# Optimization experiments

Hardware: AMD Instinct MI355X
Metric: run time of the kernel (lower is better)

The kernel has to match this reference:

```python
import jax
import jax.numpy as jnp
from jax import lax

D_MODEL = 2048
BATCH = 8
SEQ = 4096
DEPTH = 2

CTX_LEN = 256
GRID_W = 64
N_MOD = 9
D_FF = 5632
FFN_RES_WEIGHT = 0.5
EPS = 1e-6
POS_THETA = 10000.0
CHUNK = 64

D_GLA = D_MODEL // 2
GLA_HEADS = 4
GLA_DK = D_GLA // (2 * GLA_HEADS)
GLA_DV = D_GLA // GLA_HEADS
GLA_LOWRANK = 16
GLA_TAU = 16.0
GLA_LOG_DECAY_MIN = -1.0
D_RG = D_MODEL // 2
RG_BLOCKS = 8
RG_BLOCK = D_RG // RG_BLOCKS
RG_C = 8.0
CONV_W = 4
CONV_LEFT = 2
D_ML = D_MODEL
ML_HEADS = 8
ML_DV = D_ML // ML_HEADS
ML_DK = ML_DV // 2

AB_SIZES = (GLA_HEADS * GLA_DK, GLA_HEADS * GLA_DK, D_GLA, D_GLA, 2 * GLA_LOWRANK, D_RG, D_RG)
ML_SIZES = (ML_HEADS * ML_DK, ML_HEADS * ML_DK, D_ML, D_ML, 4 * ML_HEADS)
AB_COLS = sum(AB_SIZES)
ML_COLS = sum(ML_SIZES)
N_EVEN = (DEPTH + 1) // 2
N_ODD = DEPTH // 2


def rmsnorm(x, g):
    x32 = x.astype(jnp.float32)
    y = x32 * lax.rsqrt(jnp.mean(x32 * x32, axis=-1, keepdims=True) + EPS)
    return (y * g.astype(jnp.float32)).astype(x.dtype)


def modulate(h, g, shift, scale):
    return rmsnorm(h, g) * (1.0 + scale) + shift


def add_residual(h, y, g, gate, weight):
    return h + weight * gate * rmsnorm(y, g)


def swiglu(u, w_in, w_out):
    a, b = jnp.split(u @ w_in, 2, axis=-1)
    return (jax.nn.silu(a) * b) @ w_out


def ffn_sub(h, mod, ng, w_in, w_out, slot):
    u = modulate(h, ng[2 * slot], mod[:, :, 3 * slot], mod[:, :, 3 * slot + 1])
    return add_residual(h, swiglu(u, w_in, w_out), ng[2 * slot + 1], mod[:, :, 3 * slot + 2], FFN_RES_WEIGHT)


def split_cols(t, sizes):
    idx = []
    acc = 0
    for s in sizes[:-1]:
        acc += s
        idx.append(acc)
    return jnp.split(t, idx, axis=-1)


def to_heads(t, n_heads):
    b, l, _ = t.shape
    return t.reshape(b, l, n_heads, -1).transpose(0, 2, 1, 3)


def from_heads(t):
    b, h, l, d = t.shape
    return t.transpose(0, 2, 1, 3).reshape(b, l, h * d)


def to_chunks(t):
    n = t.shape[2] // CHUNK
    return jnp.moveaxis(t.reshape(t.shape[:2] + (n, CHUNK) + t.shape[3:]), 2, 0)


def from_chunks(t):
    t = jnp.moveaxis(t, 0, 2)
    return t.reshape(t.shape[:2] + (-1,) + t.shape[4:])


def pos_embed_2d(rows, dtype):
    row = jnp.repeat(jnp.arange(rows), GRID_W)
    col = jnp.tile(jnp.arange(GRID_W), rows)
    n_freq = D_MODEL // 4
    omega = POS_THETA ** (-jnp.arange(n_freq, dtype=jnp.float32) / n_freq)

    def enc(p):
        ang = p.astype(jnp.float32)[:, None] * omega[None, :]
        return jnp.concatenate([jnp.sin(ang), jnp.cos(ang)], axis=-1)

    return jnp.concatenate([enc(row), enc(col)], axis=-1).astype(dtype)


def dwconv_centred(t, w, b):
    l = t.shape[1]
    tp = jnp.pad(t, ((0, 0), (CONV_LEFT, CONV_W - 1 - CONV_LEFT), (0, 0)))
    y = b
    for tap in range(CONV_W):
        y = y + tp[:, tap:tap + l] * w[tap]
    return y


def blockdiag(t, w):
    b, l, _ = t.shape
    return jnp.einsum('blnc,ncd->blnd', t.reshape(b, l, RG_BLOCKS, RG_BLOCK), w).reshape(b, l, -1)


def lin_combine(left, right):
    a_l, b_l = left
    a_r, b_r = right
    return a_l * a_r, a_r * b_l + b_r


def rglru_dir(xb, w_a, b_a, w_i, b_i, lam, h0):
    f32 = jnp.float32
    r = jax.nn.sigmoid(blockdiag(xb, w_a.astype(f32)) + b_a.astype(f32))
    i = jax.nn.sigmoid(blockdiag(xb, w_i.astype(f32)) + b_i.astype(f32))
    log_a = -RG_C * r * jax.nn.softplus(-lam.astype(f32))
    a = jnp.exp(log_a)
    bx = jnp.sqrt(-jnp.expm1(2.0 * log_a)) * (i * xb)
    bx = bx.at[:, 0].add(a[:, 0] * h0)
    _, h = lax.associative_scan(lin_combine, (a, bx), axis=1)
    return h


def gla_scan(q, k, v, log_a, s0, readout):
    tril = jnp.tril(jnp.ones((CHUNK, CHUNK), dtype=bool))

    def body(s, inp):
        qc, kc, vc, lc = inp
        b = jnp.cumsum(lc, axis=2)
        b_last = b[:, :, -1:, :]
        s_new = jnp.exp(b_last[:, :, 0, :, None]) * s + jnp.einsum('bhjd,bhjv->bhdv', kc * jnp.exp(b_last - b), vc)
        if not readout:
            return s_new, None
        b_ref = b[:, :, CHUNK // 2:CHUNK // 2 + 1, :]
        scores = jnp.einsum('bhid,bhjd->bhij', qc * jnp.exp(b - b_ref), kc * jnp.exp(b_ref - b))
        scores = jnp.where(tril, scores, 0.0)
        o = jnp.einsum('bhij,bhjv->bhiv', scores, vc) + jnp.einsum('bhid,bhdv->bhiv', qc * jnp.exp(b), s)
        return s_new, o

    s_fin, o = lax.scan(body, s0, (to_chunks(q), to_chunks(k), to_chunks(v), to_chunks(log_a)))
    if not readout:
        return None, s_fin
    return from_chunks(o), s_fin


def mlstm_scan(q, k, v, i_pre, log_f, state, readout):
    tril = jnp.tril(jnp.ones((CHUNK, CHUNK), dtype=bool))

    def body(carry, inp):
        cm, nm, mm = carry
        qc, kc, vc, ic, fc = inp
        b = jnp.cumsum(fc, axis=-1)
        b_last = b[..., -1]
        g = b_last[..., None] - b + ic
        m_new = jnp.maximum(b_last + mm, jnp.max(g, axis=-1))
        wk = jnp.exp(g - m_new[..., None])
        decay = jnp.exp(b_last + mm - m_new)
        c_new = decay[..., None, None] * cm + jnp.einsum('bhj,bhjd,bhjv->bhdv', wk, kc, vc)
        n_new = decay[..., None] * nm + jnp.einsum('bhj,bhjd->bhd', wk, kc)
        if not readout:
            return (c_new, n_new, m_new), None
        d_log = jnp.where(tril, b[..., :, None] - b[..., None, :] + ic[..., None, :], -jnp.inf)
        inter = b + mm[..., None]
        m_row = jnp.maximum(inter, jnp.max(d_log, axis=-1))
        w_intra = jnp.exp(d_log - m_row[..., None])
        w_inter = jnp.exp(inter - m_row)
        s = jnp.einsum('bhid,bhjd->bhij', qc, kc) * w_intra
        num = jnp.einsum('bhij,bhjv->bhiv', s, vc) + w_inter[..., None] * jnp.einsum('bhid,bhdv->bhiv', qc, cm)
        den = jnp.sum(s, axis=-1) + w_inter * jnp.einsum('bhid,bhd->bhi', qc, nm)
        h = num / jnp.maximum(jnp.abs(den), jnp.exp(-m_row))[..., None]
        return (c_new, n_new, m_new), h

    st_fin, h = lax.scan(body, state, (to_chunks(q), to_chunks(k), to_chunks(v), to_chunks(i_pre), to_chunks(log_f)))
    if not readout:
        return None, st_fin
    return from_chunks(h), st_fin


def mixer_ab(u, state, w_in, w_alpha2, b_alpha, gla_g, conv_w, conv_b, w_a, b_a, w_i, b_i, lam, w_out, readout):
    f32 = jnp.float32
    s_f0, s_b0, r_f0, r_b0 = state
    q, k, v, g, lr, xr, gr = split_cols(u @ w_in, AB_SIZES)
    qh = to_heads(q.astype(f32), GLA_HEADS) * GLA_DK ** -0.5
    kh = to_heads(k.astype(f32), GLA_HEADS)
    vh = to_heads(v.astype(f32), GLA_HEADS)
    lr_f, lr_b = jnp.split(lr.astype(f32), 2, axis=-1)

    def log_decay(lr_d, d):
        z = lr_d @ w_alpha2[d].astype(f32) + b_alpha[d].astype(f32)
        return to_heads(jnp.maximum(jax.nn.log_sigmoid(z) / GLA_TAU, GLA_LOG_DECAY_MIN), GLA_HEADS)

    o_f, s_f = gla_scan(qh, kh, vh, log_decay(lr_f, 0), s_f0, readout)
    o_b, s_b = gla_scan(jnp.flip(qh, 2), jnp.flip(kh, 2), jnp.flip(vh, 2), jnp.flip(log_decay(lr_b, 1), 2), s_b0, readout)
    xb = dwconv_centred(xr, conv_w, conv_b).astype(f32)
    h_f = rglru_dir(xb, w_a[0], b_a[0], w_i[0], b_i[0], lam[0], r_f0)
    h_b = jnp.flip(rglru_dir(jnp.flip(xb, 1), w_a[1], b_a[1], w_i[1], b_i[1], lam[1], r_b0), 1)
    new_state = (s_f, s_b, h_f[:, -1], h_b[:, 0])
    if not readout:
        return None, new_state
    o = rmsnorm(o_f + jnp.flip(o_b, 2), gla_g)
    y_gla = from_heads(o).astype(u.dtype) * jax.nn.silu(g)
    y_rg = (h_f + h_b).astype(u.dtype) * jax.nn.gelu(gr)
    return jnp.concatenate([y_gla, y_rg], axis=-1) @ w_out, new_state


def mixer_c(u, state, w_in, b_gates, norm_g_h, w_out, readout):
    f32 = jnp.float32
    st_f0, st_b0 = state
    q, k, v, o, gates = split_cols(u @ w_in, ML_SIZES)
    gates = jnp.transpose(gates.astype(f32) + b_gates.astype(f32), (0, 2, 1))
    i_f, f_f, i_b, f_b = jnp.split(gates, 4, axis=1)
    qh = to_heads(q.astype(f32), ML_HEADS) * ML_DK ** -0.5
    kh = to_heads(k.astype(f32), ML_HEADS)
    vh = to_heads(v.astype(f32), ML_HEADS)
    h_f, st_f = mlstm_scan(qh, kh, vh, i_f, jax.nn.log_sigmoid(f_f), st_f0, readout)
    h_b, st_b = mlstm_scan(jnp.flip(qh, 2), jnp.flip(kh, 2), jnp.flip(vh, 2), jnp.flip(i_b, 2),
                           jnp.flip(jax.nn.log_sigmoid(f_b), 2), st_b0, readout)
    if not readout:
        return None, (st_f, st_b)
    h = rmsnorm(h_f + jnp.flip(h_b, 2), norm_g_h)
    return (jax.nn.sigmoid(o) * from_heads(h).astype(u.dtype)) @ w_out, (st_f, st_b)


def setup_inputs(seed: int = 0) -> dict:
    key = jax.random.key(seed)
    ks = jax.random.split(key, 32)
    f32 = jnp.float32

    def nrm(k, shape, scale):
        return scale * jax.random.normal(k, shape, f32)

    s = jax.random.uniform(ks[20], (N_EVEN, 2, D_RG), f32, 0.9, 0.999) ** (1.0 / RG_C)
    rg_lambda = jnp.log(s) - jnp.log1p(-s)
    ml_b_gates = jnp.concatenate([
        nrm(ks[24], (N_ODD, ML_HEADS), 0.1), 3.0 + nrm(ks[25], (N_ODD, ML_HEADS), 0.5),
        nrm(ks[26], (N_ODD, ML_HEADS), 0.1), 3.0 + nrm(ks[27], (N_ODD, ML_HEADS), 0.5)], axis=-1)
    return {
        "x": nrm(ks[0], (BATCH, SEQ, D_MODEL), 1.0),
        "c": nrm(ks[1], (BATCH, D_MODEL), 1.0),
# ... rest of the reference not shown
```

## Files before the change

kernel.hip:

```cpp
#include <hip/hip_runtime.h>
#include <cstdio>
#include <cstdint>
__device__ __forceinline__ int fresh_tid() { int t = threadIdx.x; asm volatile("" : "+v"(t)); return t; }
namespace pg8 {
#define PG8_LAS __attribute__((address_space(3)))
typedef unsigned short bf16_t;
typedef short bf16x8 __attribute__((ext_vector_type(8)));
typedef float f32x4 __attribute__((ext_vector_type(4)));
typedef unsigned u32x4 __attribute__((ext_vector_type(4)));
constexpr int BM = 256, BK = 64, HALF = 128, HTB = HALF * BK * 2  , STAGE_BYTES = 8 * HTB, NXCD = 8, WGM = 8;

__host__ __device__ __forceinline__ int lds_byte(int r, int c) { const int st = (r >> 4) * 2 + (c >> 5), rr = r & 15, cc = c & 31, ob = rr * 64 + cc * 2; return st * 1024 + (ob ^ (((ob >> 9) & 1) << 5)); }
__host__ __device__ __forceinline__ void stage_rc(int b, int& R, int& C) { const int st = b / 1024, sb = b % 1024, swz = sb ^ (((sb >> 9) & 1) << 5); R = (st >> 1) * 16 + swz / 64; C = (st & 1) * 32 + (swz % 64) / 2; }
__host__ __device__ __forceinline__ int perm32(int rho) { const int n = rho >> 4, i = rho & 15; return 8 * (i >> 2) + 4 * n + (i & 3); }

struct Unit { int pm, pn, pk, koff, nt; };
struct Gemm { const bf16_t* A; const bf16_t* Bt; int M, N, K; };

struct StaticOrder {
    int nM, nN, nwg, G, c, nt, pm0, nx;
    __host__ __device__ void init(int M, int N, int G_, int c_, int K_ = 0, int pm0_ = 0, int nx_ = NXCD) { nM = M / BM; nN = N / BM; nwg = nM * nN; G = G_; c = c_; nt = K_ / BK; pm0 = pm0_; nx = nx_; }
    __host__ __device__ bool next(int i, Unit& u) const {
        const long L = (long)i * G + c; if (L >= nwg) return false;
        int wgid = (int)L; { const int q = nwg / nx, r = nwg % nx, xcd = wgid % nx, off = wgid / nx; wgid = (xcd < r ? xcd * (q + 1) : r * (q + 1) + (xcd - r) * q) + off; }
// ... 356 lines not shown
    int G, wg, NGW;
    int grp;
    float* out; unsigned char* ws;
    const Args& A;
};
__device__ __forceinline__ bf16* gU(const Frame& F) { return (bf16*)(F.ws + WS_U + (size_t)F.grp * U_G); }
__device__ __forceinline__ bf16* gY(const Frame& F) { return (bf16*)(F.ws + WS_Y + (size_t)F.grp * Y_G); }
__device__ __forceinline__ bf16* gBIG(const Frame& F) { return (bf16*)(F.ws + WS_BIG + (size_t)F.grp * BIG_G); }
__device__ __forceinline__ float* gYC(const Frame& F) { return (float*)(F.ws + WS_Y + (size_t)F.grp * Y_G + YC_OFF); }
__device__ __forceinline__ float* gGATES(const Frame& F) { return (float*)(F.ws + WS_GATES + (size_t)F.grp * GATES_G); }
enum { I_X = 0, I_C, I_CTX, I_CCTX, I_WMOD, I_BMOD, I_NORMG, I_F1WI, I_F1WO, I_F2WI, I_F2WO, I_ABWI, I_WALPHA2, I_BALPHA, I_GLANG, I_CONVW, I_CONVB, I_RGWA, I_RGBA, I_RGWI, I_RGBI, I_LAM, I_ABWO, I_MLWI, I_MLBG, I_MLNG, I_MLWO };

__device__ __forceinline__ void pre_mod(Frame& F) {
    const int tid_ = fresh_tid(); const int lane_ = tid_ & 63, wave_ = __builtin_amdgcn_readfirstlane(tid_ >> 6), gw_ = F.wg * NWAVES + wave_; (void)lane_; (void)gw_;
    LAS float* sc = (LAS float*)F.lds;
    LAS float* red = (LAS float*)(F.lds + 9 * 2048 * 4);
    for (int i = tid_; i < 9 * 2048; i += 512) { const int bb = i >> 11, k = i & 2047; const float v = bb < 8 ? F.A.in[I_C][bb * 2048 + k] : F.A.in[I_CCTX][k]; sc[i] = v * (1.0f / (1.0f + expf(-v))); }
    __syncthreads();
    float* MOD = (float*)(F.ws + WS_MOD);
    const int q = tid_ & 15, kg = tid_ >> 4;
    for (int item = F.wg; item < 2 * 288; item += F.G) {
        const int layer = item / 288, col0 = (item % 288) * 64;
        const float* wp = F.A.in[I_WMOD] + ((size_t)layer * 2048 + (size_t)kg * 64) * 18432 + col0 + 4 * q;
        f32x4 acc[9];
#pragma unroll
        for (int bb = 0; bb < 9; ++bb) acc[bb] = (f32x4){0.f, 0.f, 0.f, 0.f};
#pragma unroll 4
        for (int kk = 0; kk < 64; ++kk) {
            const f32x4 w = *(const f32x4*)(wp + (size_t)kk * 18432);
#pragma unroll
            for (int bb = 0; bb < 9; ++bb) acc[bb] += w * sc[bb * 2048 + kg * 64 + kk];
        }
#pragma unroll
        for (int bb = 0; bb < 9; ++bb)
#pragma unroll
            for (int e = 0; e < 4; ++e) { float v = acc[bb][e]; v += __shfl_xor(v, 16); v += __shfl_xor(v, 32); acc[bb][e] = v; }
        __syncthreads();
        if (lane_ < 16) {
#pragma unroll
            for (int bb = 0; bb < 9; ++bb) *(LAS f32x4*)(red + (wave_ * 9 + bb) * 64 + 4 * q) = acc[bb];
        }
        __syncthreads();
        for (int t = tid_; t < 9 * 64; t += 512) { const int bb = t >> 6, ci = t & 63; float s = F.A.in[I_BMOD][layer * 18432 + col0 + ci];
#pragma unroll
            for (int w = 0; w < 8; ++w) s += red[(w * 9 + bb) * 64 + ci];
            MOD[((size_t)layer * 9 + bb) * 18432 + col0 + ci] = s; }
    }
    __syncthreads();
}
__device__ __forceinline__ void pre_pe(Frame& F) {
    const int tid_ = fresh_tid(); const int lane_ = tid_ & 63, wave_ = __builtin_amdgcn_readfirstlane(tid_ >> 6), gw_ = F.wg * NWAVES + wave_; (void)lane_; (void)gw_;
    float* PE = (float*)(F.ws + WS_PE);
    for (int i = F.wg * 512 + tid_; i < 64 * 512; i += F.G * 512) {
        const int p = i >> 9, f = i & 511;
        const float om = (float)exp2(-(double)f * (13.287712379549449 / 512.0));
        const float angf = (float)p * om; const double x = (double)angf;
        const double kf = rint(x * 0.6366197723675814);
        double r = fma(-kf, 1.5707963267948966, x); r = fma(-kf, 6.123233995736766e-17, r);
        const int k = ((int)kf) & 3; const double r2 = r * r;
        const double sp = r * (1.0 + r2 * (-1.0 / 6.0 + r2 * (1.0 / 120.0 + r2 * (-1.0 / 5040.0 + r2 * (1.0 / 362880.0 + r2 * (-1.0 / 39916800.0 + r2 * (1.0 / 6227020800.0)))))));
        const double cp = 1.0 + r2 * (-0.5 + r2 * (1.0 / 24.0 + r2 * (-1.0 / 720.0 + r2 * (1.0 / 40320.0 + r2 * (-1.0 / 3628800.0 + r2 * (1.0 / 479001600.0))))));
        const double s = (k == 0) ? sp : (k == 1) ? cp : (k == 2) ? -sp : -cp;
        const double c = (k == 0) ? cp : (k == 1) ? -sp : (k == 2) ? -cp : sp;
        PE[p * 1024 + f] = (float)s; PE[p * 1024 + 512 + f] = (float)c;
    }
}
template <int MAP> __device__ __forceinline__ int cvt_row(int n) {
    if (MAP == 1) return n < DFF ? ((n >> 7) << 8) + (n & 127) : (((n - DFF) >> 7) << 8) + 128 + ((n - DFF) & 127);
    if (MAP == 2) return n < 3072 ? n : (n < 3104 ? n + 2048 : n - 32);
    return n;
}
template <int MAP> __device__ __forceinline__ void cvt_item(const float* W, int K, int N, bf16* WT, LAS float* scr, int item, int lane) {
    const int nblk = N / 32, kb = item / nblk, nb = item % nblk, k0 = 64 * kb, n0 = 32 * nb;
#pragma unroll 8
    for (int i = 0; i < 32; ++i) { const int kk = 2 * i + (lane >> 5); scr[kk * 33 + (lane & 31)] = W[(size_t)(k0 + kk) * N + n0 + (lane & 31)]; }
    LDS_WAIT(); asm volatile("" ::: "memory");
    const int c = lane & 7;
#pragma unroll
    for (int j = 0; j < 4; ++j) { const int n = (lane >> 3) + 8 * j; const LAS float* s = scr + (8 * c) * 33 + n;
        u32x4 o; o.x = pk2(s[0 * 33], s[1 * 33]); o.y = pk2(s[2 * 33], s[3 * 33]); o.z = pk2(s[4 * 33], s[5 * 33]); o.w = pk2(s[6 * 33], s[7 * 33]);
        *(u32x4*)(WT + (size_t)cvt_row<MAP>(n0 + n) * K + k0 + 8 * c) = o; }
    LDS_WAIT(); asm volatile("" ::: "memory");
}
template <int LAYER> __device__ __forceinline__ void cvt_layer(Frame& F) {
    const int tid_ = fresh_tid(); const int lane_ = tid_ & 63, wave_ = __builtin_amdgcn_readfirstlane(tid_ >> 6), gw_ = F.wg * NWAVES + wave_; (void)lane_; (void)gw_;
    LAS float* scr = (LAS float*)(F.lds + wave_ * 16384);
    constexpr int I0 = 32 * 352, I1 = 88 * 64, I4 = LAYER == 0 ? 32 * 161 : 32 * 193, I5 = 32 * 64, I6 = LAYER == 0 ? 256 : 0;
    constexpr int NITEMS = 2 * I0 + 2 * I1 + I4 + I5 + I6;
    const float* f1i = F.A.in[I_F1WI] + (size_t)LAYER * D * 2 * DFF; const float* f1o = F.A.in[I_F1WO] + (size_t)LAYER * DFF * D;
    const float* f2i = F.A.in[I_F2WI] + (size_t)LAYER * D * 2 * DFF; const float* f2o = F.A.in[I_F2WO] + (size_t)LAYER * DFF * D;
    for (int it = gw_; it < NITEMS; it += F.NGW) {
        int r = it;
        if (r < I0) { cvt_item<1>(f1i, D, 2 * DFF, (bf16*)(F.ws + WS_W + LAYER * W_LAYER + W_F1I), scr, r, lane_); continue; } r -= I0;
        if (r < I1) { cvt_item<0>(f1o, DFF, D, (bf16*)(F.ws + WS_W + LAYER * W_LAYER + W_F1O), scr, r, lane_); continue; } r -= I1;
        if (r < I0) { cvt_item<1>(f2i, D, 2 * DFF, (bf16*)(F.ws + WS_W + LAYER * W_LAYER + W_F2I), scr, r, lane_); continue; } r -= I0;
        if (r < I1) { cvt_item<0>(f2o, DFF, D, (bf16*)(F.ws + WS_W + LAYER * W_LAYER + W_F2O), scr, r, lane_); continue; } r -= I1;
        if (r < I4) { if (LAYER == 0) cvt_item<2>(F.A.in[I_ABWI], D, 5152, (bf16*)(F.ws + WS_W + LAYER * W_LAYER + W_MI), scr, r, lane_); else cvt_item<0>(F.A.in[I_MLWI], D, 6176, (bf16*)(F.ws + WS_W + LAYER * W_LAYER + W_MI), scr, r, lane_); continue; } r -= I4;
        if (r < I5) { cvt_item<0>(LAYER == 0 ? F.A.in[I_ABWO] : F.A.in[I_MLWO], D, D, (bf16*)(F.ws + WS_W + LAYER * W_LAYER + W_MO), scr, r, lane_); continue; } r -= I5;
        if (LAYER == 0) { const int mi = r >> 3, sub = r & 7, dir = mi >> 4, mat = (mi >> 3) & 1, n = mi & 7;
            const float* src = (mat ? F.A.in[I_RGWI] : F.A.in[I_RGWA]) + (size_t)(dir * 8 + n) * 128 * 128;
            cvt_item<0>(src, 128, 128, (bf16*)(F.ws + WS_WRG) + (size_t)mi * 128 * 128, scr, sub, lane_); }
    }
    constexpr int PR0 = LAYER == 0 ? 5152 : 6176, PR1 = LAYER == 0 ? NP0 : NP1;
    u32x4* z = (u32x4*)((bf16*)(F.ws + WS_W + LAYER * W_LAYER + W_MI) + (size_t)PR0 * D);
    for (int i = F.wg * 512 + tid_; i < (PR1 - PR0) * D / 8; i += F.G * 512) z[i] = (u32x4){0u, 0u, 0u, 0u};
}

__device__ __forceinline__ float* hrow(Frame& F, int r) { return r < MC ? (float*)(F.ws + WS_HCTX) + (size_t)(r + F.grp * MC) * D : F.out + (size_t)((r - MC) + F.grp * MLAT) * D; }
template <bool INIT, bool HAS_Y, bool HAS_U>
__device__ __forceinline__ void nrm_rows(Frame& F, int row_lo, int row_hi, float wgt, const float* gpost, const float* mod_g, int gate_slot,
                                         const float* gpre, const float* mod_u, int shift_slot, int scale_slot) {
    const int tid_ = fresh_tid(); const int lane_ = tid_ & 63, wave_ = __builtin_amdgcn_readfirstlane(tid_ >> 6);
    constexpr int R = 8;
    const bf16* Yb = gY(F); bf16* U = gU(F); const float* PE = (const float*)(F.ws + WS_PE);
    LAS float* PS = (LAS float*)F.lds;
    const int col = 256 * wave_ + 4 * lane_;
    const int nblk = (row_hi - row_lo) / R;
    int cur_bb = -1;
    f32x4 gp = (f32x4){0.f, 0.f, 0.f, 0.f}, gt = gp, gn = gp, sh = gp, sc = gp;
    if (HAS_Y) gp = *(const f32x4*)(gpost + col);
    if (HAS_U) gn = *(const f32x4*)(gpre + col);
    __syncthreads();
    for (int blk = F.wg; blk < nblk; blk += F.G) {
        const int r0 = row_lo + blk * R;
        const int bb = r0 < MC ? 8 : F.grp * NBG + ((r0 - MC) >> 12);
        if (bb != cur_bb) { cur_bb = bb;
            if (HAS_Y) gt = *(const f32x4*)(mod_g + ((size_t)bb * 9 + gate_slot) * D + col);
            if (HAS_U) { sh = *(const f32x4*)(mod_u + ((size_t)bb * 9 + shift_slot) * D + col); sc = *(const f32x4*)(mod_u + ((size_t)bb * 9 + scale_slot) * D + col) + 1.0f; } }
        f32x4 hv[R];
#pragma unroll
        for (int i = 0; i < R; ++i) { const int r = r0 + i;
            if (INIT) {
                if (r < MC) hv[i] = *(const f32x4*)(F.A.in[I_CTX] + (size_t)(r + F.grp * MC) * D + col);
                else { const int t = (r - MC) & (SEQ - 1), prow = t >> 6, pcol = t & 63;
                    const f32x4 xv = *(const f32x4*)(F.A.in[I_X] + (size_t)((r - MC) + F.grp * MLAT) * D + col);
                    const f32x4 pv = col < 1024 ? *(const f32x4*)(PE + prow * 1024 + col) : *(const f32x4*)(PE + pcol * 1024 + col - 1024);
                    hv[i] = xv + pv; }
            } else hv[i] = *(const f32x4*)(hrow(F, r) + col);
        }
        if (HAS_Y) {
            f32x4 yv[R];
#pragma unroll
            for (int i = 0; i < R; ++i) {
                if (r0 < MC) { const float* yc = gYC(F) + (size_t)(r0 + i) * D + col;
                    f32x4 s = *(const f32x4*)yc;
#pragma unroll
                    for (int k = 1; k < KSPLIT; ++k) s = s + *(const f32x4*)(yc + (size_t)k * MC * D);
                    yv[i] = s; }
                else { const u32x2 w = *(const u32x2*)(Yb + (size_t)(r0 + i) * D + col); yv[i] = (f32x4){bflo(w.x), bfhi(w.x), bflo(w.y), bfhi(w.y)}; } }
#pragma unroll
            for (int i = 0; i < R; ++i) { const float ss = wave_sum((yv[i].x * yv[i].x + yv[i].y * yv[i].y) + (yv[i].z * yv[i].z + yv[i].w * yv[i].w)); if (lane_ == 0) PS[i * 8 + wave_] = ss; }
            asm volatile("s_waitcnt lgkmcnt(0)" ::: "memory"); __builtin_amdgcn_s_barrier(); asm volatile("" ::: "memory");
#pragma unroll
            for (int i = 0; i < R; ++i) { const f32x4 p0 = *(const LAS f32x4*)(PS + i * 8), p1 = *(const LAS f32x4*)(PS + i * 8 + 4);
                const float tot = ((p0.x + p0.y) + (p0.z + p0.w)) + ((p1.x + p1.y) + (p1.z + p1.w));
                const float r1 = rsqrtf(tot * (1.0f / D) + EPS) * wgt;
                hv[i] = hv[i] + gt * (yv[i] * r1 * gp); }
        }
        if (INIT || HAS_Y) {
#pragma unroll
            for (int i = 0; i < R; ++i) *(f32x4*)(hrow(F, r0 + i) + col) = hv[i];
        }
        if (HAS_U) {
#pragma unroll
            for (int i = 0; i < R; ++i) { const float ss = wave_sum((hv[i].x * hv[i].x + hv[i].y * hv[i].y) + (hv[i].z * hv[i].z + hv[i].w * hv[i].w)); if (lane_ == 0) PS[64 + i * 8 + wave_] = ss; }
            asm volatile("s_waitcnt lgkmcnt(0)" ::: "memory"); __builtin_amdgcn_s_barrier(); asm volatile("" ::: "memory");
#pragma unroll
            for (int i = 0; i < R; ++i) { const f32x4 p0 = *(const LAS f32x4*)(PS + 64 + i * 8), p1 = *(const LAS f32x4*)(PS + 64 + i * 8 + 4);
                const float tot = ((p0.x + p0.y) + (p0.z + p0.w)) + ((p1.x + p1.y) + (p1.z + p1.w));
                const float r2 = rsqrtf(tot * (1.0f / D) + EPS);
                const f32x4 u = (hv[i] * r2 * gn) * sc + sh;
                u32x2 w; w.x = pk2(u.x, u.y); w.y = pk2(u.z, u.w);
                *(u32x2*)(U + (size_t)(r0 + i) * D + col) = w; }
        }
        if (!HAS_Y || !HAS_U) { asm volatile("s_waitcnt lgkmcnt(0)" ::: "memory"); __builtin_amdgcn_s_barrier(); asm volatile("" ::: "memory"); }
    }
    __syncthreads();
}

__device__ __forceinline__ void unpack8(const u32x4 v, float (&f)[8]) { f[0] = bflo(v.x); f[1] = bfhi(v.x); f[2] = bflo(v.y); f[3] = bfhi(v.y); f[4] = bflo(v.z); f[5] = bfhi(v.z); f[6] = bflo(v.w); f[7] = bfhi(v.w); }
__device__ __forceinline__ u32x4 pack8(const float (&f)[8]) { u32x4 o; o.x = pk2(f[0], f[1]); o.y = pk2(f[2], f[3]); o.z = pk2(f[4], f[5]); o.w = pk2(f[6], f[7]); return o; }
__device__ __forceinline__ void comb0_rows(Frame& F, int row_lo, int row_hi) {
    const int tid_ = fresh_tid(); const int lane_ = tid_ & 63, wave_ = __builtin_amdgcn_readfirstlane(tid_ >> 6), gw_ = F.wg * NWAVES + wave_; (void)lane_; (void)gw_;
    const bf16* OFb = gY(F); const bf16* OBb = OFb + (size_t)M * 1024; const bf16* HFb = OBb + (size_t)M * 1024; const bf16* HBb = HFb + (size_t)M * 1024;
    const bf16* P = gBIG(F); bf16* U = gU(F); const float* gg = F.A.in[I_GLANG];
    const int e0 = 16 * lane_;
    for (int r = row_lo + gw_; r < row_hi; r += F.NGW) {
#pragma unroll
        for (int part = 0; part < 2; ++part) {
            const bf16* fa = (part ? HFb : OFb) + (size_t)r * 1024 + e0; const bf16* fb = (part ? HBb : OBb) + (size_t)r * 1024 + e0;
            const bf16* gp = P + (size_t)r * NP0 + (part ? 4096 : 2048) + e0;
            float a[2][8], b8[8], g[2][8];
            unpack8(*(const u32x4*)fa, a[0]); unpack8(*(const u32x4*)(fa + 8), a[1]);
            unpack8(*(const u32x4*)fb, b8);
#pragma unroll
            for (int e = 0; e < 8; ++e) a[0][e] += b8[e];
            unpack8(*(const u32x4*)(fb + 8), b8);
#pragma unroll
            for (int e = 0; e < 8; ++e) a[1][e] += b8[e];
            unpack8(*(const u32x4*)gp, g[0]); unpack8(*(const u32x4*)(gp + 8), g[1]);
            float o[2][8];
            if (part == 0) {
                float ss = 0.f;
#pragma unroll
                for (int c = 0; c < 2; ++c)
#pragma unroll
                    for (int e = 0; e < 8; ++e) ss += a[c][e] * a[c][e];
                ss += __shfl_xor(ss, 1); ss += __shfl_xor(ss, 2); ss += __shfl_xor(ss, 4); ss += __shfl_xor(ss, 8);
                const float rr = rsqrtf(ss * (1.0f / 256.0f) + EPS);
#pragma unroll
                for (int c = 0; c < 2; ++c)
#pragma unroll
                    for (int e = 0; e < 8; ++e) o[c][e] = a[c][e] * rr * gg[(e0 & 255) + 8 * c + e] * silu_f(g[c][e]);
            } else {
#pragma unroll
                for (int c = 0; c < 2; ++c)
#pragma unroll
                    for (int e = 0; e < 8; ++e) o[c][e] = a[c][e] * gelu_tanh_f(g[c][e]);
            }
            bf16* up = U + (size_t)r * D + part * 1024 + e0;
            *(u32x4*)up = pack8(o[0]); *(u32x4*)(up + 8) = pack8(o[1]);
        }
    }
}
__device__ __forceinline__ void comb1_rows(Frame& F, int row_lo, int row_hi) {
    const int tid_ = fresh_tid(); const int lane_ = tid_ & 63, wave_ = __builtin_amdgcn_readfirstlane(tid_ >> 6), gw_ = F.wg * NWAVES + wave_; (void)lane_; (void)gw_;
    const bf16* HFb = gY(F); const bf16* HBb = HFb + (size_t)M * D;
    const bf16* P = gBIG(F); bf16* U = gU(F); const float* gg = F.A.in[I_MLNG];
    const int e0 = 32 * lane_;
    for (int r = row_lo + gw_; r < row_hi; r += F.NGW) {
        float a[32]; float ss = 0.f;
#pragma unroll
        for (int c = 0; c < 4; ++c) { float x8[8], y8[8]; unpack8(*(const u32x4*)(HFb + (size_t)r * D + e0 + 8 * c), x8); unpack8(*(const u32x4*)(HBb + (size_t)r * D + e0 + 8 * c), y8);
#pragma unroll
            for (int e = 0; e < 8; ++e) { a[8 * c + e] = x8[e] + y8[e]; ss += a[8 * c + e] * a[8 * c + e]; } }
        ss += __shfl_xor(ss, 1); ss += __shfl_xor(ss, 2); ss += __shfl_xor(ss, 4);
        const float rr = rsqrtf(ss * (1.0f / 256.0f) + EPS);
#pragma unroll
        for (int c = 0; c < 4; ++c) { float g8[8], o8[8]; unpack8(*(const u32x4*)(P + (size_t)r * NP1 + 4096 + e0 + 8 * c), g8);
#pragma unroll
            for (int e = 0; e < 8; ++e) o8[e] = a[8 * c + e] * rr * gg[((e0 + 8 * c) & 255) + e] * sigmoid_f(g8[e]);
            *(u32x4*)(U + (size_t)r * D + e0 + 8 * c) = pack8(o8); }
    }
}

#define WG_BAR() do { asm volatile("s_waitcnt lgkmcnt(0)" ::: "memory"); __builtin_amdgcn_s_barrier(); asm volatile("" ::: "memory"); } while (0)
__device__ __forceinline__ int chunk_rlo(int b, int dir, int c) {
    return c < 4 ? b * CTXL + (dir ? (CTXL - 64 - 64 * c) : 64 * c) : MC + b * SEQ + (dir ? (SEQ - 64 - 64 * (c - 4)) : 64 * (c - 4));
}
__device__ __forceinline__ bf16x8 tr_frag(LAS unsigned char* tile, int pitch, int k0, int c0, int lane) {
    const int g = lane >> 4, q = (lane & 15) >> 2, p = lane & 3;
    LAS unsigned char* a0 = tile + (k0 + 8 * g + q) * pitch + (c0 + 4 * p) * 2;
    const bf16x4 lo = __builtin_amdgcn_ds_read_tr16_b64_v4i16((LAS bf16x4*)a0);
    const bf16x4 hi = __builtin_amdgcn_ds_read_tr16_b64_v4i16((LAS bf16x4*)(a0 + 4 * pitch));
    return __builtin_shufflevector(lo, hi, 0, 1, 2, 3, 4, 5, 6, 7);
}
__device__ __forceinline__ u32x4 scale8(const u32x4 v, float s) {
    u32x4 o; o.x = pk2(bflo(v.x) * s, bfhi(v.x) * s); o.y = pk2(bflo(v.y) * s, bfhi(v.y) * s); o.z = pk2(bflo(v.z) * s, bfhi(v.z) * s); o.w = pk2(bflo(v.w) * s, bfhi(v.w) * s); return o;
}
// ... 223 lines not shown
    RG_PREFETCH(0);
    for (int c = 0; c < NCH; ++c) {
        const int L = c < 4 ? CTXL : SEQ, cs = c < 4 ? c : c - 4, base = c < 4 ? b * CTXL : MC + b * SEQ;
        const int t0 = dir ? L - 64 * (cs + 1) : 64 * cs;
#pragma unroll
        for (int e = 0; e < 3; ++e) { const int id = tid + 512 * e, rr = id >> 4; if (rr < 68) *(LAS u32x4*)(lds + O_XR + rr * 256 + 16 * (id & 15)) = px[e]; }
        if (c + 1 < NCH) RG_PREFETCH(c + 1);
        WG_BAR();
        {
            const f32x2 w0 = *(const LAS f32x2*)(CW + 0 * 128 + 2 * ch2), w1 = *(const LAS f32x2*)(CW + 1 * 128 + 2 * ch2), w2_ = *(const LAS f32x2*)(CW + 2 * 128 + 2 * ch2), w3 = *(const LAS f32x2*)(CW + 3 * 128 + 2 * ch2), cb = *(const LAS f32x2*)(CW + 512 + 2 * ch2);
            f32x2 xw[11];
#pragma unroll
            for (int rr = 0; rr < 11; ++rr) { const unsigned u = *(const LAS unsigned*)(lds + O_XR + (8 * tg + rr) * 256 + 4 * ch2); xw[rr].x = bflo(u); xw[rr].y = bfhi(u); }
#pragma unroll
            for (int jj = 0; jj < 8; ++jj) {
                f32x2 y = cb; y += xw[jj] * w0; y += xw[jj + 1] * w1; y += xw[jj + 2] * w2_; y += xw[jj + 3] * w3;
                *(LAS f32x2*)(lds + O_XBF + (8 * tg + jj) * PXF + 8 * ch2) = y;
                *(LAS unsigned*)(lds + O_XBH + (8 * tg + jj) * PXH + 4 * ch2) = pk2(y.x, y.y);
            }
        }
        WG_BAR();
#pragma unroll
        for (int tb = 0; tb < 4; ++tb) {
            f32x4 ga = (f32x4){0.f, 0.f, 0.f, 0.f}, gi = (f32x4){0.f, 0.f, 0.f, 0.f};
            bf16x8 Bx[4];
#pragma unroll
            for (int ks = 0; ks < 4; ++ks) Bx[ks] = *(const LAS bf16x8*)(lds + O_XBH + (16 * tb + fr) * PXH + (32 * ks + 8 * fq) * 2);
#pragma unroll
            for (int ks = 0; ks < 4; ++ks) { ga = __builtin_amdgcn_mfma_f32_16x16x32_bf16(Afr[0][ks], Bx[ks], ga, 0, 0, 0); gi = __builtin_amdgcn_mfma_f32_16x16x32_bf16(Afr[1][ks], Bx[ks], gi, 0, 0, 0); }
            const int t = 16 * tb + fr;
            const f32x4 xb = *(const LAS f32x4*)(lds + O_XBF + t * PXF + (16 * wave + 4 * fq) * 4);
            f32x4 av, bx;
#pragma unroll
            for (int r = 0; r < 4; ++r) { const float rg = sigmoid_f(ga[r] + bav[r]), ig = sigmoid_f(gi[r] + biv[r]); const float la = c8[r] * rg;
                av[r] = __expf(la); bx[r] = sqrtf(-expm1f(2.0f * la)) * (ig * xb[r]); }
            *(LAS f32x4*)(lds + O_AA + t * PXF + (16 * wave + 4 * fq) * 4) = av;
            *(LAS f32x4*)(lds + O_BX + t * PXF + (16 * wave + 4 * fq) * 4) = bx;
        }
        WG_BAR();
        if (tid < 128) {
            bf16* hp = hout + (size_t)(base + t0) * 1024 + 128 * n + tid;
            for (int s8 = 0; s8 < 64; s8 += 8) {
                float av8[8], bx8[8];
#pragma unroll
                for (int e = 0; e < 8; ++e) { const int jj = dir ? 63 - (s8 + e) : s8 + e; av8[e] = *(const LAS float*)(lds + O_AA + jj * PXF + 4 * tid); bx8[e] = *(const LAS float*)(lds + O_BX + jj * PXF + 4 * tid); }
#pragma unroll
                for (int e = 0; e < 8; ++e) { const int jj = dir ? 63 - (s8 + e) : s8 + e; hst = av8[e] * hst + bx8[e]; hp[(size_t)jj * 1024] = (bf16)f2bf(hst); }
            }
        }
    }
#undef RG_PREFETCH
    __syncthreads();
}

#ifndef MK_LAST_PHASE
#define MK_LAST_PHASE 24
#endif
constexpr int NPH = 24;
__global__ void __launch_bounds__(NWAVES * 64, 2) mk_fwd(Args args) {
    extern __shared__ __attribute__((aligned(16))) unsigned char lds_raw[];
    const int GA = (int)gridDim.x, bx = (int)blockIdx.x;
    const int grp = (bx >> 2) & 1, gi = ((bx >> 3) << 2) | (bx & 3), GG = GA >> 1;
    Frame FA{(LAS unsigned char*)lds_raw, GA, bx, GA * NWAVES, 0, args.out, args.ws, args};
    Frame F{(LAS unsigned char*)lds_raw, GG, gi, GG * NWAVES, grp, args.out, args.ws, args};
    volatile LAS unsigned* MISC = (volatile LAS unsigned*)(F.lds + LDSCTL_OFF);
    for (int u = threadIdx.x; u < (LDS_BYTES - LDSCTL_OFF) / 4; u += NWAVES * 64) ((LAS unsigned*)(F.lds + LDSCTL_OFF))[u] = 0u;
    __syncthreads();
    const int lo = args.ph_lo, hi = args.ph_hi;
    unsigned* ctl = (unsigned*)(F.ws + WS_CTL);
    XcdBarrier barA = xcd_barrier_post(ctl + CW_BAR, MISC + 8, (unsigned)GA);
    XcdBarrier barG = xcd_barrier_post(ctl + CW_BAR + (1 + grp) * XCD_BAR_WORDS, MISC + 12, (unsigned)GG);
#ifndef MK_REP_GEMM
#define MK_REP_GEMM 1
#endif
#ifndef MK_REP_SCAN
#define MK_REP_SCAN 1
#endif
#ifndef MK_REP_COMB
#define MK_REP_COMB 1
#endif
#ifndef MK_REP_CVT
#define MK_REP_CVT 1
#endif
#ifndef MK_OFFMASK
#define MK_OFFMASK 0x7FF
#endif
#ifndef MK_PREMASK
#define MK_PREMASK 3
#endif
#define IN(k) (lo <= (k) && (k) < hi)
#define INL(o) (((MK_OFFMASK >> (o)) & 1) && IN(pb + (o)))
#define SEAM(k) do { if (IN(k) && IN((k) + 1)) xcd_barrier(barG); } while (0)
    float* MOD = (float*)(F.ws + WS_MOD);
    bf16* U = gU(F); bf16* Yb = gY(F); bf16* BIG = gBIG(F); float* GATES = gGATES(F); float* YC = gYC(F);

    if ((MK_PREMASK & 1) && IN(0)) { pre_mod(FA); pre_pe(FA); for (int rep_ = 0; rep_ < MK_REP_CVT; ++rep_) cvt_layer<0>(FA); }
    if (IN(0) && IN(1)) xcd_barrier(barA);
    if ((MK_PREMASK & 2) && IN(1)) {
        if (grp == 1) {
            for (int rep_ = 0; rep_ < MK_REP_CVT; ++rep_) cvt_layer<1>(F);
            xcd_barrier(barG);
            if (gi == 0 && threadIdx.x == 0) __hip_atomic_store(ctl + CW_W1READY, 1u, __ATOMIC_RELAXED, __HIP_MEMORY_SCOPE_AGENT);
        }
        nrm_rows<true, false, true>(F, 0, M, 0.f, nullptr, nullptr, 0, F.A.in[I_NORMG], MOD, 0, 1);
    }
    SEAM(1);
    for (int layer = 0; layer < 2; ++layer) {
        const int pb = 2 + 11 * layer; const bool last = layer == 1;
        const float* ng = F.A.in[I_NORMG] + (size_t)layer * 6 * D; const float* modl = MOD + (size_t)layer * 9 * 18432;
        const int NP = layer == 0 ? NP0 : NP1;
        const int rlo2 = last ? MC : 0;
        const unsigned char* W = F.ws + WS_W + (size_t)layer * W_LAYER;
        if (layer == 1 && IN(pb)) {
            if (threadIdx.x == 0) { unsigned sp = 0; while (__hip_atomic_load(ctl + CW_W1READY, __ATOMIC_RELAXED, __HIP_MEMORY_SCOPE_AGENT) == 0u) { __builtin_amdgcn_s_sleep(4); if (++sp > (1u << 22)) { atomicAdd(ctl + CW_BAR + XB_TMO, 1u); break; } }
                __builtin_amdgcn_fence(__ATOMIC_ACQUIRE, "agent"); asm volatile("s_waitcnt vmcnt(0)" ::: "memory"); }
            __syncthreads();
        }
        if (INL(0)) { pg8::Gemm g{U, (const bf16*)(W + W_F1I), M, 2 * DFF, D}; pg8::StaticOrder S; S.init(M, 2 * DFF, F.G, F.wg, D, 0, 4); pg8::EpiSwiglu E{BIG, DFF};
            for (int rep_ = 0; rep_ < MK_REP_GEMM; ++rep_) pg8::gemm_phase<pg8::EpiSwiglu, pg8::StaticOrder, PG8_ALIGN, PG8_SP2>(F.lds, g, S, E); }
        SEAM(pb + 0);
        if (INL(1)) {
            pg8::Gemm g{BIG, (const bf16*)(W + W_F1O), M, D, DFF}; pg8::MixedOrder S; S.init(MLAT, D, F.G, F.wg, DFF, MC / 256, MC, KSPLIT, 4);
            pg8::EpiY E{Yb, D, YC, (size_t)MC * D, DFF / 64};
            for (int rep_ = 0; rep_ < MK_REP_GEMM; ++rep_) pg8::gemm_phase<pg8::EpiY, pg8::MixedOrder, PG8_ALIGN, PG8_SP2>(F.lds, g, S, E);
        }
        SEAM(pb + 1);
        if (INL(2)) nrm_rows<false, true, true>(F, 0, M, 0.5f, ng + 1 * D, modl, 2, ng + 2 * D, modl, 3, 4);
        SEAM(pb + 2);
        if (INL(3)) { pg8::Gemm g{U, (const bf16*)(W + W_MI), M, NP, D}; pg8::StaticOrder S; S.init(M, NP, F.G, F.wg, D, 0, 4); pg8::EpiProj E{BIG, NP, GATES, NP / 256 - 1};
            for (int rep_ = 0; rep_ < MK_REP_GEMM; ++rep_) pg8::gemm_phase<pg8::EpiProj, pg8::StaticOrder, PG8_ALIGN, PG8_SP2>(F.lds, g, S, E); }
        SEAM(pb + 3);
        if (INL(4)) {
            if (layer == 0) {
                bf16* OFb = Yb; bf16* OBb = OFb + (size_t)M * 1024; bf16* HFb = OBb + (size_t)M * 1024; bf16* HBb = HFb + (size_t)M * 1024;
                for (int item = F.wg; item < 128 * MK_REP_SCAN; item += F.G) { const int it = item & 127;
                    if (it < 64) { const int ci = it >> 1, vh = it & 1, b = ci >> 3, h = (ci >> 1) & 3, dir = ci & 1;
                        chain_scan<0>(F.lds, BIG, NP0, h * 128, 512 + h * 128, 1024 + h * 256 + vh * 128, GATES, dir * 16, b, dir,
                                      dir ? OBb : OFb, 1024, h * 256 + vh * 128, true, F.A.in[I_WALPHA2] + (size_t)dir * 16 * 512 + h * 128, F.A.in[I_BALPHA] + dir * 512 + h * 128, 0.f, 0.f);
                    } else { const int ri = it - 64, b = ri >> 4, n = (ri >> 1) & 7, dir = ri & 1;
                        rg_chain(F.lds, BIG, b, n, dir, (const bf16*)(F.ws + WS_WRG), F.A.in[I_LAM], F.A.in[I_RGBA], F.A.in[I_RGBI], F.A.in[I_CONVW], F.A.in[I_CONVB], dir ? HBb : HFb);
                    }
                }
            } else {
                bf16* HFb = Yb; bf16* HBb = HFb + (size_t)M * D;
                for (int item = F.wg; item < 128 * MK_REP_SCAN; item += F.G) { const int it = item & 127; const int ci = it >> 1, vh = it & 1, b = ci >> 4, h = (ci >> 1) & 7, dir = ci & 1;
                    chain_scan<1>(F.lds, BIG, NP1, h * 128, 1024 + h * 128, 2048 + h * 256 + vh * 128, GATES, dir * 16 + h, b, dir,
                                  dir ? HBb : HFb, D, h * 256 + vh * 128, false, nullptr, nullptr, F.A.in[I_MLBG][dir * 16 + h], F.A.in[I_MLBG][dir * 16 + 8 + h]);
                }
            }
        }
        SEAM(pb + 4);
        if (INL(5)) { for (int rep_ = 0; rep_ < MK_REP_COMB; ++rep_) { if (layer == 0) comb0_rows(F, 0, M); else comb1_rows(F, MC, M); } }
        SEAM(pb + 5);
        if (INL(6)) {
            pg8::Gemm g{U, (const bf16*)(W + W_MO), M, D, D}; pg8::MixedOrder S; S.init(MLAT, D, F.G, F.wg, D, MC / 256, last ? 0 : MC, KSPLIT, 4);
            pg8::EpiY E{Yb, D, YC, (size_t)MC * D, D / 64};
            for (int rep_ = 0; rep_ < MK_REP_GEMM; ++rep_) pg8::gemm_phase<pg8::EpiY, pg8::MixedOrder, PG8_ALIGN, PG8_SP2>(F.lds, g, S, E);
        }
        SEAM(pb + 6);
        if (INL(7)) nrm_rows<false, true, true>(F, rlo2, M, 1.0f, ng + 3 * D, modl, 5, ng + 4 * D, modl, 6, 7);
        SEAM(pb + 7);
        if (INL(8)) { pg8::Gemm g{U + (size_t)rlo2 * D, (const bf16*)(W + W_F2I), M - rlo2, 2 * DFF, D}; pg8::StaticOrder S; S.init(M - rlo2, 2 * DFF, F.G, F.wg, D, 0, 4); pg8::EpiSwiglu E{BIG + (size_t)rlo2 * DFF, DFF};
            for (int rep_ = 0; rep_ < MK_REP_GEMM; ++rep_) pg8::gemm_phase<pg8::EpiSwiglu, pg8::StaticOrder, PG8_ALIGN, PG8_SP2>(F.lds, g, S, E); }
        SEAM(pb + 8);
        if (INL(9)) {
            pg8::Gemm g{BIG, (const bf16*)(W + W_F2O), M, D, DFF}; pg8::MixedOrder S; S.init(MLAT, D, F.G, F.wg, DFF, MC / 256, last ? 0 : MC, KSPLIT, 4);
            pg8::EpiY E{Yb, D, YC, (size_t)MC * D, DFF / 64};
            for (int rep_ = 0; rep_ < MK_REP_GEMM; ++rep_) pg8::gemm_phase<pg8::EpiY, pg8::MixedOrder, PG8_ALIGN, PG8_SP2>(F.lds, g, S, E);
        }
        SEAM(pb + 9);
        if (INL(10)) {
            if (!last) nrm_rows<false, true, true>(F, 0, M, 0.5f, ng + 5 * D, modl, 8, F.A.in[I_NORMG] + 6 * D, MOD + (size_t)9 * 18432, 0, 1);
            else nrm_rows<false, true, false>(F, MC, M, 0.5f, ng + 5 * D, modl, 8, nullptr, nullptr, 0, 0);
        }
        SEAM(pb + 10);
    }
#undef IN
#undef SEAM
}

extern "C" void kernel_launch(void* const* d_in, const int* in_sizes, int n_in, void* d_out, int out_size, void* d_ws, size_t ws_size, hipStream_t stream) {
    static int grid = 0;
    if (grid == 0) {
        if (n_in != 27 || out_size != NB * SEQ * D || ws_size < WS_END) { fprintf(stderr, "kernel_launch: unexpected problem (n_in %d, out %d, ws %zu; need ws >= %zu); nothing launched\n", n_in, out_size, ws_size, (size_t)WS_END); grid = -1; return; }
        int dev = 0, cus = 0, per_cu = 0;
        if (hipGetDevice(&dev) != hipSuccess || hipDeviceGetAttribute(&cus, hipDeviceAttributeMultiprocessorCount, dev) != hipSuccess) { fprintf(stderr, "kernel_launch: device query failed\n"); grid = -1; return; }
        if (hipFuncSetAttribute((const void*)mk_fwd, hipFuncAttributeMaxDynamicSharedMemorySize, LDS_BYTES) != hipSuccess) { fprintf(stderr, "kernel_launch: hipFuncSetAttribute failed\n"); grid = -1; return; }
        if (hipOccupancyMaxActiveBlocksPerMultiprocessor(&per_cu, (const void*)mk_fwd, NWAVES * 64, LDS_BYTES) != hipSuccess || per_cu < 1)
            fprintf(stderr, "kernel_launch: note: occupancy query reports %d workgroups per CU\n", per_cu);
        (void)hipGetLastError();
        grid = cus;
        if (grid % 8 != 0) { fprintf(stderr, "kernel_launch: %d CUs; this kernel splits the grid into two groups of whole XCD octets and needs a multiple of 16; nothing launched\n", cus); grid = -1; return; }
    }
    if (grid < 0) return;
    if (hipMemsetAsync((char*)d_ws + WS_CTL, 0, CTL_ZERO_BYTES, stream) != hipSuccess) { fprintf(stderr, "kernel_launch: memset failed\n"); return; }
    Args a{};
    for (int i = 0; i < 27; ++i) a.in[i] = (const float*)d_in[i];
// ... 7 lines not shown
```

Before: 12.18 ms.

## Split layer-1 weight conversion across both groups and prefetch rows in norm

```diff
diff --git a/kernel.hip b/kernel.hip
--- a/kernel.hip
+++ b/kernel.hip
@@ -462,14 +462,15 @@
         *(u32x4*)(WT + (size_t)cvt_row<MAP>(n0 + n) * K + k0 + 8 * c) = o; }
     LDS_WAIT(); asm volatile("" ::: "memory");
 }
-template <int LAYER> __device__ __forceinline__ void cvt_layer(Frame& F) {
+template <int LAYER> __device__ __forceinline__ void cvt_layer(Frame& F, int pct_lo = 0, int pct_hi = 100) {
     const int tid_ = fresh_tid(); const int lane_ = tid_ & 63, wave_ = __builtin_amdgcn_readfirstlane(tid_ >> 6), gw_ = F.wg * NWAVES + wave_; (void)lane_; (void)gw_;
     LAS float* scr = (LAS float*)(F.lds + wave_ * 16384);
     constexpr int I0 = 32 * 352, I1 = 88 * 64, I4 = LAYER == 0 ? 32 * 161 : 32 * 193, I5 = 32 * 64, I6 = LAYER == 0 ? 256 : 0;
     constexpr int NITEMS = 2 * I0 + 2 * I1 + I4 + I5 + I6;
     const float* f1i = F.A.in[I_F1WI] + (size_t)LAYER * D * 2 * DFF; const float* f1o = F.A.in[I_F1WO] + (size_t)LAYER * DFF * D;
     const float* f2i = F.A.in[I_F2WI] + (size_t)LAYER * D * 2 * DFF; const float* f2o = F.A.in[I_F2WO] + (size_t)LAYER * DFF * D;
-    for (int it = gw_; it < NITEMS; it += F.NGW) {
+    const int it_lo = (int)((long)NITEMS * pct_lo / 100), it_hi = (int)((long)NITEMS * pct_hi / 100);
+    for (int it = it_lo + gw_; it < it_hi; it += F.NGW) {
         int r = it;
         if (r < I0) { cvt_item<1>(f1i, D, 2 * DFF, (bf16*)(F.ws + WS_W + LAYER * W_LAYER + W_F1I), scr, r, lane_); continue; } r -= I0;
         if (r < I1) { cvt_item<0>(f1o, DFF, D, (bf16*)(F.ws + WS_W + LAYER * W_LAYER + W_F1O), scr, r, lane_); continue; } r -= I1;
@@ -483,7 +484,7 @@
     }
     constexpr int PR0 = LAYER == 0 ? 5152 : 6176, PR1 = LAYER == 0 ? NP0 : NP1;
     u32x4* z = (u32x4*)((bf16*)(F.ws + WS_W + LAYER * W_LAYER + W_MI) + (size_t)PR0 * D);
-    for (int i = F.wg * 512 + tid_; i < (PR1 - PR0) * D / 8; i += F.G * 512) z[i] = (u32x4){0u, 0u, 0u, 0u};
+    if (pct_hi == 100) for (int i = F.wg * 512 + tid_; i < (PR1 - PR0) * D / 8; i += F.G * 512) z[i] = (u32x4){0u, 0u, 0u, 0u};
 }
 
 __device__ __forceinline__ float* hrow(Frame& F, int r) { return r < MC ? (float*)(F.ws + WS_HCTX) + (size_t)(r + F.grp * MC) * D : F.out + (size_t)((r - MC) + F.grp * MLAT) * D; }
@@ -501,23 +502,28 @@
     if (HAS_Y) gp = *(const f32x4*)(gpost + col);
     if (HAS_U) gn = *(const f32x4*)(gpre + col);
     __syncthreads();
-    for (int blk = F.wg; blk < nblk; blk += F.G) {
+    f32x4 hn[R]; u32x2 yn[R];
+#define NRM_LOAD(blk_) do { const int r0_ = row_lo + (blk_) * R; \
+        _Pragma("unroll") for (int i = 0; i < R; ++i) { const int r = r0_ + i; \
+            if (INIT) hn[i] = r < MC ? *(const f32x4*)(F.A.in[I_CTX] + (size_t)(r + F.grp * MC) * D + col) : *(const f32x4*)(F.A.in[I_X] + (size_t)((r - MC) + F.grp * MLAT) * D + col); \
+            else hn[i] = *(const f32x4*)(hrow(F, r) + col); \
+            if (HAS_Y) { if (r0_ >= MC) yn[i] = *(const u32x2*)(Yb + (size_t)r * D + col); } } } while (0)
+    int blk = F.wg;
+    if (blk < nblk) NRM_LOAD(blk);
+    for (; blk < nblk; blk += F.G) {
         const int r0 = row_lo + blk * R;
         const int bb = r0 < MC ? 8 : F.grp * NBG + ((r0 - MC) >> 12);
         if (bb != cur_bb) { cur_bb = bb;
             if (HAS_Y) gt = *(const f32x4*)(mod_g + ((size_t)bb * 9 + gate_slot) * D + col);
             if (HAS_U) { sh = *(const f32x4*)(mod_u + ((size_t)bb * 9 + shift_slot) * D + col); sc = *(const f32x4*)(mod_u + ((size_t)bb * 9 + scale_slot) * D + col) + 1.0f; } }
-        f32x4 hv[R];
-#pragma unroll
-        for (int i = 0; i < R; ++i) { const int r = r0 + i;
-            if (INIT) {
-                if (r < MC) hv[i] = *(const f32x4*)(F.A.in[I_CTX] + (size_t)(r + F.grp * MC) * D + col);
-                else { const int t = (r - MC) & (SEQ - 1), prow = t >> 6, pcol = t & 63;
-                    const f32x4 xv = *(const f32x4*)(F.A.in[I_X] + (size_t)((r - MC) + F.grp * MLAT) * D + col);
-                    const f32x4 pv = col < 1024 ? *(const f32x4*)(PE + prow * 1024 + col) : *(const f32x4*)(PE + pcol * 1024 + col - 1024);
-                    hv[i] = xv + pv; }
-            } else hv[i] = *(const f32x4*)(hrow(F, r) + col);
-        }
+        f32x4 hv[R]; u32x2 yr[R];
+#pragma unroll
+        for (int i = 0; i < R; ++i) { hv[i] = hn[i]; yr[i] = yn[i]; }
+        if (blk + F.G < nblk) NRM_LOAD(blk + F.G);
+        if (INIT) { if (r0 >= MC) {
+#pragma unroll
+            for (int i = 0; i < R; ++i) { const int t = (r0 + i - MC) & (SEQ - 1), prow = t >> 6, pcol = t & 63;
+                hv[i] = hv[i] + (col < 1024 ? *(const f32x4*)(PE + prow * 1024 + col) : *(const f32x4*)(PE + pcol * 1024 + col - 1024)); } } }
         if (HAS_Y) {
             f32x4 yv[R];
 #pragma unroll
@@ -527,7 +533,7 @@
 #pragma unroll
                     for (int k = 1; k < KSPLIT; ++k) s = s + *(const f32x4*)(yc + (size_t)k * MC * D);
                     yv[i] = s; }
-                else { const u32x2 w = *(const u32x2*)(Yb + (size_t)(r0 + i) * D + col); yv[i] = (f32x4){bflo(w.x), bfhi(w.x), bflo(w.y), bfhi(w.y)}; } }
+                else yv[i] = (f32x4){bflo(yr[i].x), bfhi(yr[i].x), bflo(yr[i].y), bfhi(yr[i].y)}; }
 #pragma unroll
             for (int i = 0; i < R; ++i) { const float ss = wave_sum((yv[i].x * yv[i].x + yv[i].y * yv[i].y) + (yv[i].z * yv[i].z + yv[i].w * yv[i].w)); if (lane_ == 0) PS[i * 8 + wave_] = ss; }
             asm volatile("s_waitcnt lgkmcnt(0)" ::: "memory"); __builtin_amdgcn_s_barrier(); asm volatile("" ::: "memory");
@@ -555,6 +561,7 @@
         }
         if (!HAS_Y || !HAS_U) { asm volatile("s_waitcnt lgkmcnt(0)" ::: "memory"); __builtin_amdgcn_s_barrier(); asm volatile("" ::: "memory"); }
     }
+#undef NRM_LOAD
     __syncthreads();
 }
 
@@ -944,6 +951,9 @@
 #ifndef MK_REP_CVT
 #define MK_REP_CVT 1
 #endif
+#ifndef MK_CVT_SPLIT
+#define MK_CVT_SPLIT 30
+#endif
 #ifndef MK_OFFMASK
 #define MK_OFFMASK 0x7FF
 #endif
@@ -959,14 +969,11 @@
     if ((MK_PREMASK & 1) && IN(0)) { pre_mod(FA); pre_pe(FA); for (int rep_ = 0; rep_ < MK_REP_CVT; ++rep_) cvt_layer<0>(FA); }
     if (IN(0) && IN(1)) xcd_barrier(barA);
     if ((MK_PREMASK & 2) && IN(1)) {
-        if (grp == 1) {
-            for (int rep_ = 0; rep_ < MK_REP_CVT; ++rep_) cvt_layer<1>(F);
-            xcd_barrier(barG);
-            if (gi == 0 && threadIdx.x == 0) __hip_atomic_store(ctl + CW_W1READY, 1u, __ATOMIC_RELAXED, __HIP_MEMORY_SCOPE_AGENT);
-        }
+        for (int rep_ = 0; rep_ < MK_REP_CVT; ++rep_) { if (grp == 0) cvt_layer<1>(F, 0, MK_CVT_SPLIT); else cvt_layer<1>(F, MK_CVT_SPLIT, 100); }
         nrm_rows<true, false, true>(F, 0, M, 0.f, nullptr, nullptr, 0, F.A.in[I_NORMG], MOD, 0, 1);
     }
     SEAM(1);
+    if (IN(1) && IN(2) && gi == 0 && threadIdx.x == 0) __hip_atomic_store(ctl + CW_W1READY + 64 * grp, 1u, __ATOMIC_RELAXED, __HIP_MEMORY_SCOPE_AGENT);
     for (int layer = 0; layer < 2; ++layer) {
         const int pb = 2 + 11 * layer; const bool last = layer == 1;
         const float* ng = F.A.in[I_NORMG] + (size_t)layer * 6 * D; const float* modl = MOD + (size_t)layer * 9 * 18432;
@@ -974,7 +981,7 @@
         const int rlo2 = last ? MC : 0;
         const unsigned char* W = F.ws + WS_W + (size_t)layer * W_LAYER;
         if (layer == 1 && IN(pb)) {
-            if (threadIdx.x == 0) { unsigned sp = 0; while (__hip_atomic_load(ctl + CW_W1READY, __ATOMIC_RELAXED, __HIP_MEMORY_SCOPE_AGENT) == 0u) { __builtin_amdgcn_s_sleep(4); if (++sp > (1u << 22)) { atomicAdd(ctl + CW_BAR + XB_TMO, 1u); break; } }
+            if (threadIdx.x == 0) { unsigned sp = 0; while (__hip_atomic_load(ctl + CW_W1READY, __ATOMIC_RELAXED, __HIP_MEMORY_SCOPE_AGENT) == 0u || __hip_atomic_load(ctl + CW_W1READY + 64, __ATOMIC_RELAXED, __HIP_MEMORY_SCOPE_AGENT) == 0u) { __builtin_amdgcn_s_sleep(4); if (++sp > (1u << 22)) { atomicAdd(ctl + CW_BAR + XB_TMO, 1u); break; } }
                 __builtin_amdgcn_fence(__ATOMIC_ACQUIRE, "agent"); asm volatile("s_waitcnt vmcnt(0)" ::: "memory"); }
             __syncthreads();
         }
```

After: 11.90 ms. 2.3% less time.
